# Kernel tuning notes

Hardware: AMD Instinct MI355X
Metric: run time of the kernel (lower is better)

Reference implementation:

```python
"""Hybrid diffusion / flow-matching backbone: 4 layers over [context prefix | latent grid tokens].

Inputs:
  x      (BATCH, SEQ, D_MODEL)      noisy latent tokens, row = t // GRID_W, col = t % GRID_W
  c      (BATCH, D_MODEL)           per-sample conditioning (timestep + pooled condition)
  ctx    (BATCH, CTX_LEN, D_MODEL)  context tokens (un-noised prefix, no grid, no position)
  c_ctx  (D_MODEL,)                 learned constant modulation vector for context tokens
  plus all layer weights (see setup_inputs).
Output:
  (BATCH, SEQ, D_MODEL) latent residual stream after DEPTH layers.

Even layers: FNet-style 2-D Fourier mixing channel groups + grouped-query attention (QK-norm,
2-D axial rotary) as parallel head groups behind one combined input projection and one output
projection. Odd layers: bidirectional multi-scale retention in chunkwise-recurrent form.
Every layer is followed by a dense SwiGLU FFN. All sub-layers are adaLN-modulated.
"""
import jax
import jax.numpy as jnp
from jax import lax

D_MODEL = 2048
BATCH = 8
SEQ = 2048
DEPTH = 4

GRID_W = 64
CTX_LEN = 256
F32 = jnp.float32
EPS = 1e-6
ROPE_BASE = 10000.0
N_MOD = 6
N_EVEN = (DEPTH + 1) // 2
N_ODD = DEPTH // 2

FOURIER_GROUPS = 4
FOURIER_GROUP_DIM = D_MODEL // 16
FOURIER_DIM = FOURIER_GROUPS * FOURIER_GROUP_DIM
ATTN_HEAD_DIM = 128
ATTN_HEADS = (D_MODEL - FOURIER_DIM) // ATTN_HEAD_DIM
ATTN_KV_HEADS = 4
ATTN_GROUP = ATTN_HEADS // ATTN_KV_HEADS
ATTN_Q_BLOCK = 128
EVEN_IN_DIM = FOURIER_DIM + (ATTN_HEADS + 2 * ATTN_KV_HEADS) * ATTN_HEAD_DIM
EVEN_MIX_DIM = FOURIER_DIM + ATTN_HEADS * ATTN_HEAD_DIM

RET_HEADS = 8
RET_QK_DIM = D_MODEL // RET_HEADS
RET_V_DIM = 2 * RET_QK_DIM
RET_CHUNK = 128
ODD_IN_DIM = 2 * RET_HEADS * RET_QK_DIM + 2 * RET_HEADS * RET_V_DIM
ODD_MIX_DIM = RET_HEADS * RET_V_DIM

FFN_DIM = -(-8 * D_MODEL // 768) * 256


def rms_norm(x, eps=EPS):
    xf = x.astype(F32)
    return (xf * lax.rsqrt(jnp.mean(xf * xf, axis=-1, keepdims=True) + eps)).astype(x.dtype)


def modulate(x, shift, scale):
    return rms_norm(x) * (1.0 + scale) + shift


def grid_positions(n_tokens):
    rows = n_tokens // GRID_W
    row = jnp.repeat(jnp.arange(rows, dtype=jnp.int32), GRID_W)
    col = jnp.tile(jnp.arange(GRID_W, dtype=jnp.int32), rows)
    return row, col


def rope_1d(x, pos):
    dp = x.shape[-1]
    inv = ROPE_BASE ** (-jnp.arange(0, dp, 2, dtype=F32) / dp)
    ang = pos.astype(F32)[:, None] * inv[None, :]
    cos = jnp.cos(ang)[None, :, None, :]
    sin = jnp.sin(ang)[None, :, None, :]
    x1, x2 = jnp.split(x.astype(F32), 2, axis=-1)
    return jnp.concatenate([x1 * cos - x2 * sin, x2 * cos + x1 * sin], axis=-1).astype(x.dtype)


def axial_rope(x, row, col):
    half = x.shape[-1] // 2
    return jnp.concatenate([rope_1d(x[..., :half], row), rope_1d(x[..., half:], col)], axis=-1)


def head_rms_norm(x, gain):
    return rms_norm(x) * gain


def fourier_mix(u):
    b, t, _ = u.shape
    uf = u.astype(F32).reshape(b, t, FOURIER_GROUPS, FOURIER_GROUP_DIM)
    y = jnp.fft.fftn(uf, axes=(1, 3), norm='ortho').real
    return y.reshape(b, t, FOURIER_DIM).astype(u.dtype)


def softmax_attend(q, k, v):
    s = jnp.einsum('bqkgd,bskd->bkgqs', q.astype(F32), k.astype(F32)) * (ATTN_HEAD_DIM ** -0.5)
    p = jax.nn.softmax(s, axis=-1)
    return jnp.einsum('bkgqs,bskd->bqkgd', p, v.astype(F32)).astype(q.dtype)


def blocked_attend(q, k, v):
    b, t = q.shape[:2]
    nb = t // ATTN_Q_BLOCK
    qb = jnp.moveaxis(q.reshape(b, nb, ATTN_Q_BLOCK, *q.shape[2:]), 1, 0)
    ob = lax.map(lambda blk: softmax_attend(blk, k, v), qb)
    return jnp.moveaxis(ob, 0, 1).reshape(q.shape)


def split_even(p):
    b, t, _ = p.shape
    hq = ATTN_HEADS * ATTN_HEAD_DIM
    hkv = ATTN_KV_HEADS * ATTN_HEAD_DIM
    f, q, k, v = jnp.split(p, [FOURIER_DIM, FOURIER_DIM + hq, FOURIER_DIM + hq + hkv], axis=-1)
    return (f, q.reshape(b, t, ATTN_HEADS, ATTN_HEAD_DIM),
            k.reshape(b, t, ATTN_KV_HEADS, ATTN_HEAD_DIM),
            v.reshape(b, t, ATTN_KV_HEADS, ATTN_HEAD_DIM))


def group_heads(q):
    b, t = q.shape[:2]
    return q.reshape(b, t, ATTN_KV_HEADS, ATTN_GROUP, ATTN_HEAD_DIM)


def fourier_gqa_mixer(u_ctx, u_lat, w_in, w_out, q_gain, k_gain, need_ctx):
    b, n_lat, _ = u_lat.shape
    row, col = grid_positions(n_lat)
    f_c, q_c, k_c, v_c = split_even(u_ctx @ w_in)
    f_l, q_l, k_l, v_l = split_even(u_lat @ w_in)
    k_c = head_rms_norm(k_c, k_gain)
    k_l = axial_rope(head_rms_norm(k_l, k_gain), row, col)
    q_l = axial_rope(head_rms_norm(q_l, q_gain), row, col)
    k_all = jnp.concatenate([k_l, k_c], axis=1)
    v_all = jnp.concatenate([v_l, v_c], axis=1)
    a_l = blocked_attend(group_heads(q_l), k_all, v_all).reshape(b, n_lat, -1)
    o_l = jnp.concatenate([fourier_mix(f_l), a_l], axis=-1) @ w_out
    o_c = None
    if need_ctx:
        q_c = head_rms_norm(q_c, q_gain)
        a_c = softmax_attend(group_heads(q_c), k_c, v_c).reshape(b, u_ctx.shape[1], -1)
        o_c = jnp.concatenate([fourier_mix(f_c), a_c], axis=-1) @ w_out
    return o_c, o_l


def retention_scan(q, k, v, log_gamma, init_state, strict):
    b, h, t, _ = q.shape
    dv = v.shape[-1]
    n = t // RET_CHUNK
    idx = jnp.arange(RET_CHUNK, dtype=F32)
    diff = idx[:, None] - idx[None, :]
    lg = log_gamma.astype(F32)[:, None, None]
    mask = diff > 0 if strict else diff >= 0
    inner_decay = jnp.where(mask, jnp.exp(jnp.maximum(diff, 0.0) * lg), 0.0)
    q_decay = jnp.exp((idx + 1.0) * lg[:, :, 0])[..., None]
    k_decay = jnp.exp((RET_CHUNK - 1.0 - idx) * lg[:, :, 0])[..., None]
    chunk_decay = jnp.exp(RET_CHUNK * lg)

    def to_chunks(a):
        return jnp.moveaxis(a.reshape(b, h, n, RET_CHUNK, a.shape[-1]), 2, 0)

    def step(state, inp):
        qc, kc, vc = inp
        scores = jnp.einsum('bhid,bhjd->bhij', qc, kc) * inner_decay
        out = (jnp.einsum('bhij,bhje->bhie', scores, vc)
               + jnp.einsum('bhid,bhde->bhie', qc * q_decay, state))
        state = state * chunk_decay + jnp.einsum('bhjd,bhje->bhde', kc * k_decay, vc)
        return state, out

    final, out = lax.scan(step, init_state, (to_chunks(q), to_chunks(k), to_chunks(v)))
    return jnp.moveaxis(out, 0, 2).reshape(b, h, t, dv), final


def bidir_retention(q, k, v, lg_fwd, lg_bwd, init_fwd, init_bwd):
    o_f, s_f = retention_scan(q, k, v, lg_fwd, init_fwd, False)
    flip = lambda a: jnp.flip(a, axis=2)
    o_b, s_b = retention_scan(flip(q), flip(k), flip(v), lg_bwd, init_bwd, True)
    return o_f + flip(o_b), s_f, s_b


def split_odd(p):
    b, t, _ = p.shape
    dqk = RET_HEADS * RET_QK_DIM
    dvv = RET_HEADS * RET_V_DIM
    q, k, v, g = jnp.split(p, [dqk, 2 * dqk, 2 * dqk + dvv], axis=-1)
    return (q.reshape(b, t, RET_HEADS, RET_QK_DIM), k.reshape(b, t, RET_HEADS, RET_QK_DIM),
            v.reshape(b, t, RET_HEADS, RET_V_DIM), g)


def retention_mixer(u_ctx, u_lat, w_in, w_out, lg_fwd, lg_bwd, need_ctx):
    b, n_lat, _ = u_lat.shape
    row, col = grid_positions(n_lat)
    q_c, k_c, v_c, g_c = split_odd(u_ctx @ w_in)
    q_l, k_l, v_l, g_l = split_odd(u_lat @ w_in)
    q_l = axial_rope(q_l, row, col)
    k_l = axial_rope(k_l, row, col)
    bhtd = lambda a: jnp.swapaxes(a, 1, 2).astype(F32)
    k_scale = RET_QK_DIM ** -0.5
    zero = jnp.zeros((b, RET_HEADS, RET_QK_DIM, RET_V_DIM), F32)
    o_c, s_f, s_b = bidir_retention(bhtd(q_c), bhtd(k_c) * k_scale, bhtd(v_c), lg_fwd, lg_bwd, zero, zero)
    o_l, _, _ = bidir_retention(bhtd(q_l), bhtd(k_l) * k_scale, bhtd(v_l), lg_fwd, lg_bwd, s_f, s_b)

    def finish(o, g):
        t = o.shape[2]
        o = rms_norm(jnp.swapaxes(o, 1, 2)).reshape(b, t, ODD_MIX_DIM).astype(g.dtype)
        return (jax.nn.silu(g) * o) @ w_out

    out_l = finish(o_l, g_l)
    out_c = finish(o_c, g_c) if need_ctx else None
    return out_c, out_l


def swiglu(u, w_in, w_out):
    gate, up = jnp.split(u @ w_in, 2, axis=-1)
    return (jax.nn.silu(gate) * up) @ w_out


def setup_inputs(seed: int = 0) -> dict:
    key = jax.random.key(seed)
    ks = jax.random.split(key, 17)

    def dense(k, shape, fan_in):
        return jax.random.normal(k, shape, F32) * (fan_in ** -0.5)

    ret_base = jnp.log1p(-jnp.exp2(-5.0 - jnp.arange(RET_HEADS, dtype=F32)))
    return {
        'x': jax.random.normal(ks[0], (BATCH, SEQ, D_MODEL), F32),
        'c': jax.random.normal(ks[1], (BATCH, D_MODEL), F32),
        'ctx': jax.random.normal(ks[2], (BATCH, CTX_LEN, D_MODEL), F32),
        'c_ctx': jax.random.normal(ks[3], (D_MODEL,), F32),
        'w_mod': dense(ks[4], (DEPTH, D_MODEL, N_MOD * D_MODEL), D_MODEL),
        'b_mod': 0.01 * jax.random.normal(ks[5], (DEPTH, N_MOD * D_MODEL), F32),
        'w_in_even': dense(ks[6], (N_EVEN, D_MODEL, EVEN_IN_DIM), D_MODEL),
        'w_out_even': dense(ks[7], (N_EVEN, EVEN_MIX_DIM, D_MODEL), EVEN_MIX_DIM),
        'q_gain_even': 1.0 + 0.02 * jax.random.normal(ks[8], (N_EVEN, ATTN_HEAD_DIM), F32),
        'k_gain_even': 1.0 + 0.02 * jax.random.normal(ks[9], (N_EVEN, ATTN_HEAD_DIM), F32),
        'w_in_odd': dense(ks[10], (N_ODD, D_MODEL, ODD_IN_DIM), D_MODEL),
        'w_out_odd': dense(ks[11], (N_ODD, ODD_MIX_DIM, D_MODEL), ODD_MIX_DIM),
        'log_decay_fwd': ret_base[None] * (1.0 + 0.05 * jax.random.normal(ks[12], (N_ODD, RET_HEADS), F32)),
        'log_decay_bwd': ret_base[None] * (1.0 + 0.05 * jax.random.normal(ks[13], (N_ODD, RET_HEADS), F32)),
        'w_ffn_in': dense(ks[14], (DEPTH, D_MODEL, 2 * FFN_DIM), D_MODEL),
        'w_ffn_out': dense(ks[15], (DEPTH, FFN_DIM, D_MODEL), FFN_DIM),
    }


def reference(x, c, ctx, c_ctx, w_mod, b_mod, w_in_even, w_out_even, q_gain_even, k_gain_even,
              w_in_odd, w_out_odd, log_decay_fwd, log_decay_bwd, w_ffn_in, w_ffn_out):
    h_lat, h_ctx = x, ctx
    cond_lat = jax.nn.silu(c)
    cond_ctx = jax.nn.silu(c_ctx)[None]
    for i in range(DEPTH):
        need_ctx = i < DEPTH - 1
        mod_l = (cond_lat @ w_mod[i] + b_mod[i])[:, None, :]
        mod_c = (cond_ctx @ w_mod[i] + b_mod[i])[:, None, :]
        sh1, sc1, g1, sh2, sc2, g2 = jnp.split(mod_l, N_MOD, axis=-1)
        csh1, csc1, cg1, csh2, csc2, cg2 = jnp.split(mod_c, N_MOD, axis=-1)
        u_l = modulate(h_lat, sh1, sc1)
        u_c = modulate(h_ctx, csh1, csc1)
        j = i // 2
        if i % 2 == 0:
            o_c, o_l = fourier_gqa_mixer(u_c, u_l, w_in_even[j], w_out_even[j],
                                         q_gain_even[j], k_gain_even[j], need_ctx)
        else:
            o_c, o_l = retention_mixer(u_c, u_l, w_in_odd[j], w_out_odd[j],
                                       log_decay_fwd[j], log_decay_bwd[j], need_ctx)
        h_lat = h_lat + g1 * o_l
        h_lat = h_lat + g2 * swiglu(modulate(h_lat, sh2, sc2), w_ffn_in[i], w_ffn_out[i])
        if need_ctx:
            h_ctx = h_ctx + cg1 * o_c
            h_ctx = h_ctx + cg2 * swiglu(modulate(h_ctx, csh2, csc2), w_ffn_in[i], w_ffn_out[i])
    return h_lat
```

## Files before the change

### kernel.hip

```cpp
#include <hip/hip_runtime.h>
#include <cstdio>
#include <cstdint>
#include <cmath>
#ifndef WGM_SET
#define WGM_SET 8
#endif
namespace pg8 {
#define PG8_LAS __attribute__((address_space(3)))
typedef unsigned short bf16_t;
typedef short bf16x8 __attribute__((ext_vector_type(8)));
typedef float f32x4 __attribute__((ext_vector_type(4)));
typedef unsigned u32x4 __attribute__((ext_vector_type(4)));
constexpr int BM = 256, BK = 64, HALF = 128, HTB = HALF * BK * 2  , STAGE_BYTES = 8 * HTB, NXCD = 8, WGM = WGM_SET;

__host__ __device__ __forceinline__ int lds_byte(int r, int c) { const int st = (r >> 4) * 2 + (c >> 5), rr = r & 15, cc = c & 31, ob = rr * 64 + cc * 2; return st * 1024 + (ob ^ (((ob >> 9) & 1) << 5)); }
__host__ __device__ __forceinline__ void stage_rc(int b, int& R, int& C) { const int st = b / 1024, sb = b % 1024, swz = sb ^ (((sb >> 9) & 1) << 5); R = (st >> 1) * 16 + swz / 64; C = (st & 1) * 32 + (swz % 64) / 2; }
__host__ __device__ __forceinline__ int perm32(int rho) { const int n = rho >> 4, i = rho & 15; return 8 * (i >> 2) + 4 * n + (i & 3); }

struct Unit { int pm, pn, kt0, nkt, split; };
struct Gemm { const bf16_t* A; const bf16_t* Bt; int M, N, K; };

#ifndef WGM_WIDE
#define WGM_WIDE WGM
#endif
// ... 937 lines not shown
    f32x4 st[2][8];
#pragma unroll
    for (int a = 0; a < 2; ++a)
#pragma unroll
        for (int e = 0; e < 8; ++e) st[a][e] = (f32x4){0.f, 0.f, 0.f, 0.f};
    const int kr = tid >> 5, vr = tid >> 4;
    const float cd = __builtin_amdgcn_exp2f(64.0f * lg2);
    v4u kreg[4], qreg[4], vreg[2];
#define RET_ROWBASE(n) (dir == 0 ? (b * TPB + ((n) < 4 ? SEQ + 64 * (n) : 64 * (n) - CTXL)) : (b * TPB + ((n) < 4 ? SEQ + 255 - 64 * (n) : 2303 - 64 * (n))))
#define RET_LOAD(n) do { const int rb_ = RET_ROWBASE(n), sg_ = dir == 0 ? 1 : -1; \
        _Pragma("unroll") for (int x = 0; x < 4; ++x) { const size_t ro_ = (size_t)(rb_ + sg_ * (kr + 16 * x)) * OIN; kreg[x] = *(const GAS v4u*)(Pk + ro_); qreg[x] = *(const GAS v4u*)(Pq + ro_); } \
        _Pragma("unroll") for (int x = 0; x < 2; ++x) vreg[x] = *(const GAS v4u*)(Pv + (size_t)(rb_ + sg_ * (vr + 32 * x)) * OIN); } while (0)
    RET_LOAD(0);
    for (int n = 0; n < 36; ++n) {
        const int rowbase = RET_ROWBASE(n), sgn = dir == 0 ? 1 : -1;
#pragma unroll
        for (int x = 0; x < 4; ++x) { *(LAS v4u*)(lds + K_OFF + (kr + 16 * x) * K_LD + (tid & 31) * 16) = kreg[x]; *(LAS v4u*)(lds + Q_OFF + (kr + 16 * x) * Q_LD + (tid & 31) * 16) = qreg[x]; }
#pragma unroll
        for (int x = 0; x < 2; ++x) { const float kd = __builtin_amdgcn_exp2f((float)(63 - (vr + 32 * x)) * lg2); const v4u r = vreg[x];
            *(LAS v4u*)(lds + V_OFF + (vr + 32 * x) * V_LD + (tid & 15) * 16) = (v4u){pk2(bflo(r.x) * kd, bfhi(r.x) * kd), pk2(bflo(r.y) * kd, bfhi(r.y) * kd), pk2(bflo(r.z) * kd, bfhi(r.z) * kd), pk2(bflo(r.w) * kd, bfhi(r.w) * kd)}; }
        RET_BAR();
#if RET_EARLY_LOAD
        if (n + 1 < 36) RET_LOAD(n + 1);
#endif
        float lg2v = lg2; int gl = g, cl = c; asm volatile("" : "+v"(lg2v), "+v"(gl), "+v"(cl));
#define RD_Q(s)    lds16(lds + Q_OFF + (16 * wi + c) * Q_LD + (32 * (s) + 8 * g) * 2)
#define RD_K(jt, s) lds16(lds + K_OFF + (16 * (jt) + c) * K_LD + (32 * (s) + 8 * g) * 2)
#define RD_ST(et, s) lds16(lds + ST_OFF + (64 * we + 16 * (et) + c) * ST_LD + (32 * (s) + 8 * g) * 2)
        f32x4 sT[4], O[4];
#pragma unroll
        for (int jt = 0; jt < 4; ++jt) { sT[jt] = (f32x4){0.f, 0.f, 0.f, 0.f}; O[jt] = (f32x4){0.f, 0.f, 0.f, 0.f}; }
        {
            bf16x8 qc = RD_Q(0), qn = qc, kf[4], sf[4];
#pragma unroll
            for (int jt = 0; jt < 4; ++jt) kf[jt] = RD_K(jt, 0);
#pragma unroll
            for (int s = 0; s < 8; ++s) {
#pragma unroll
                for (int et = 0; et < 4; ++et) sf[et] = RD_ST(et, s);
                RET_SB();
#pragma unroll
                for (int jt = 0; jt < 4; ++jt) sT[jt] = __builtin_amdgcn_mfma_f32_16x16x32_bf16(kf[jt], qc, sT[jt], 0, 0, 0);
                RET_SB();
                if (s < 7) { qn = RD_Q(s + 1);
#pragma unroll
                    for (int jt = 0; jt < 4; ++jt) kf[jt] = RD_K(jt, s + 1); }
                RET_SB();
#pragma unroll
                for (int et = 0; et < 4; ++et) O[et] = __builtin_amdgcn_mfma_f32_16x16x32_bf16(qc, sf[et], O[et], 0, 0, 0);
                RET_SB();
                qc = qn;
            }
        }
        s16x4 vlo[4][2], vhi[4][2];
#pragma unroll
        for (int et = 0; et < 4; ++et)
#pragma unroll
            for (int s2 = 0; s2 < 2; ++s2) { const LAS unsigned char* vp = lds + V_OFF + (32 * s2 + 4 * g + q4) * V_LD + (64 * we + 16 * et + 4 * p4) * 2; vlo[et][s2] = ldstr(vp); vhi[et][s2] = ldstr(vp + 16 * V_LD); }
        RET_SB();
#pragma unroll
        for (int et = 0; et < 4; ++et) O[et] = O[et] * cd;
        bf16x8 pA[2];
#pragma unroll
        for (int s2 = 0; s2 < 2; ++s2) { float v[8];
#pragma unroll
            for (int jj = 0; jj < 8; ++jj) { const int jt = 2 * s2 + (jj >> 2), r = jj & 3, diff = (16 * wi + cl) - (16 * jt + 4 * gl + r);
                const bool keep = dir == 0 ? diff >= 0 : diff > 0;
                v[jj] = keep ? sT[jt][r] : 0.f; }
            pA[s2] = pack8(v); }
        RET_SB();
        s16x4 klo[2][2], khi[2][2];
#pragma unroll
        for (int s2 = 0; s2 < 2; ++s2)
#pragma unroll
            for (int dt = 0; dt < 2; ++dt) { const LAS unsigned char* kp = lds + K_OFF + (32 * s2 + 4 * g + q4) * K_LD + (32 * w + 8 * p4 + 4 * dt) * 2; klo[s2][dt] = ldstr(kp); khi[s2][dt] = ldstr(kp + 16 * K_LD); }
        RET_SB();
#pragma unroll
        for (int et = 0; et < 4; ++et)
#pragma unroll
            for (int s2 = 0; s2 < 2; ++s2) O[et] = __builtin_amdgcn_mfma_f32_16x16x32_bf16(pA[s2], cat8(vlo[et][s2], vhi[et][s2]), O[et], 0, 0, 0);
        RET_SB();
#define RD_V4(it) cat8(ldstr(lds + V_OFF + (32 * ((it) >> 3) + 4 * g + q4) * V_LD + (16 * ((it) & 7) + 4 * p4) * 2), ldstr(lds + V_OFF + (32 * ((it) >> 3) + 4 * g + q4 + 16) * V_LD + (16 * ((it) & 7) + 4 * p4) * 2))
        bf16x8 vbc = RD_V4(0), vbn = vbc;
        RET_SB();
#pragma unroll
        for (int a = 0; a < 2; ++a)
#pragma unroll
            for (int e = 0; e < 8; ++e) st[a][e] *= cd;
        bf16x8 ka[2][2];
#pragma unroll
        for (int s2 = 0; s2 < 2; ++s2)
#pragma unroll
            for (int dt = 0; dt < 2; ++dt) ka[s2][dt] = cat8(klo[s2][dt], khi[s2][dt]);
        { bf16* ob = Oo + (size_t)(dir == 0 ? rowbase : rowbase - 63) * OMIX;
#pragma unroll
            for (int r = 0; r < 4; ++r) { const int i = 16 * wi + 4 * g + r; const float rf = __builtin_amdgcn_exp2f((float)(16 * wi + 4 * gl + r - 63) * lg2v);
                const unsigned off = (unsigned)(dir == 0 ? i : 63 - i) * OMIX;
#pragma unroll
                for (int et = 0; et < 4; ++et) ob[off + 16 * et] = (bf16)(pk2(O[et][r] * rf, 0.f) & 0xffffu); } }
        RET_SB();
#pragma unroll
        for (int it = 0; it < 16; ++it) {
            if (it < 15) vbn = RD_V4(it + 1);
            RET_SB();
            st[0][it & 7] = __builtin_amdgcn_mfma_f32_16x16x32_bf16(ka[it >> 3][0], vbc, st[0][it & 7], 0, 0, 0);
            st[1][it & 7] = __builtin_amdgcn_mfma_f32_16x16x32_bf16(ka[it >> 3][1], vbc, st[1][it & 7], 0, 0, 0);
            RET_SB();
            vbc = vbn;
        }
#undef RD_Q
#undef RD_K
#undef RD_ST
#undef RD_V4
        RET_BAR();
        if (n + 1 < 36) {
#pragma unroll
            for (int et = 0; et < 8; ++et)
                *(LAS v4u*)(lds + ST_OFF + (16 * et + c) * ST_LD + (32 * w + 8 * g) * 2) = (v4u){pk2(st[0][et][0], st[0][et][1]), pk2(st[0][et][2], st[0][et][3]), pk2(st[1][et][0], st[1][et][1]), pk2(st[1][et][2], st[1][et][3])};
        }
    }
#undef RET_LOAD
#undef RET_ROWBASE
}

__device__ __forceinline__ void ret_item_spec(LAS unsigned char* lds, const bf16* P, bf16* Odir, int b, int h, int dir, int es, float lg, int noctx) {
    int tid = threadIdx.x; asm volatile("" : "+v"(tid));
    const int w = __builtin_amdgcn_readfirstlane(tid >> 6), lane = tid & 63, g = lane >> 4, c = lane & 15, q4 = c >> 2, p4 = c & 3;
    const float lg2 = lg * 1.4426950408889634f;
    const bf16* Pq = P + h * 256 + (tid & 31) * 8; const bf16* Pk = Pq + 2048; const bf16* Pv = P + 4096 + h * 512 + es * 128 + (tid & 15) * 8;
    { unsigned z_ = 0u; asm volatile("" : "+v"(z_));
      for (int i = tid; i < 128 * ST_LD / 16; i += NWAVES * 64) *(LAS v4u*)(lds + ST_OFF + i * 16) = (v4u){z_, z_, z_, z_}; }
    const int kr = (tid & 255) >> 5, vr = (tid & 255) >> 4;
    const float cd = __builtin_amdgcn_exp2f(64.0f * lg2);
#define RET_ROWBASE(n) (dir == 0 ? (b * TPB + ((n) < 4 ? SEQ + 64 * (n) : 64 * (n) - CTXL)) : (b * TPB + ((n) < 4 ? SEQ + 255 - 64 * (n) : 2303 - 64 * (n))))
#define RET_LOADA(n) do { const int rb_ = RET_ROWBASE(n), sg_ = dir == 0 ? 1 : -1; \
        _Pragma("unroll") for (int x = 0; x < 8; ++x) { const size_t ro_ = (size_t)(rb_ + sg_ * (kr + 8 * x)) * OIN; kreg[x] = *(const GAS v4u*)(Pk + ro_); qreg[x] = *(const GAS v4u*)(Pq + ro_); } } while (0)
#define RET_STAGEA() do { \
        _Pragma("unroll") for (int x = 0; x < 8; ++x) { *(LAS v4u*)(lds + K_OFF + (kr + 8 * x) * K_LD + (tid & 31) * 16) = kreg[x]; *(LAS v4u*)(lds + Q_OFF + (kr + 8 * x) * Q_LD + (tid & 31) * 16) = qreg[x]; } } while (0)
#define RET_LOADB(n) do { const int rb_ = RET_ROWBASE(n), sg_ = dir == 0 ? 1 : -1; \
        _Pragma("unroll") for (int x = 0; x < 4; ++x) vreg[x] = *(const GAS v4u*)(Pv + (size_t)(rb_ + sg_ * (vr + 16 * x)) * OIN); } while (0)
#define RET_STAGEB() do { \
        _Pragma("unroll") for (int x = 0; x < 4; ++x) { const float kd = __builtin_amdgcn_exp2f((float)(63 - (vr + 16 * x)) * lg2); const v4u r = vreg[x]; \
            *(LAS v4u*)(lds + V_OFF + (vr + 16 * x) * V_LD + (tid & 15) * 16) = (v4u){pk2(bflo(r.x) * kd, bfhi(r.x) * kd), pk2(bflo(r.y) * kd, bfhi(r.y) * kd), pk2(bflo(r.z) * kd, bfhi(r.z) * kd), pk2(bflo(r.w) * kd, bfhi(r.w) * kd)}; } } while (0)
    if (w < 4) {
        const int wa = w;
        bf16* Oo = Odir + h * 512 + es * 128 + c;
        v4u kreg[8], qreg[8];
        RET_LOADA(0);
        for (int n = 0; n < 36; ++n) {
            const int rowbase = RET_ROWBASE(n);
            RET_STAGEA();
            RET_BAR();
            if (n + 1 < 36) RET_LOADA(n + 1);
            if (!(noctx && n < 4)) {
            float lg2v = lg2; int gl = g, cl = c; asm volatile("" : "+v"(lg2v), "+v"(gl), "+v"(cl));
#define RD_Q(s)    lds16(lds + Q_OFF + (16 * wa + c) * Q_LD + (32 * (s) + 8 * g) * 2)
#define RD_K(jt, s) lds16(lds + K_OFF + (16 * (jt) + c) * K_LD + (32 * (s) + 8 * g) * 2)
#define RD_ST(et, s) lds16(lds + ST_OFF + (16 * (et) + c) * ST_LD + (32 * (s) + 8 * g) * 2)
            f32x4 sT[4], O[8];
#pragma unroll
            for (int jt = 0; jt < 4; ++jt) sT[jt] = (f32x4){0.f, 0.f, 0.f, 0.f};
#pragma unroll
            for (int et = 0; et < 8; ++et) O[et] = (f32x4){0.f, 0.f, 0.f, 0.f};
            {
                bf16x8 q0 = RD_Q(0), q1, k0[4], k1[4], sf[8];
#pragma unroll
                for (int jt = 0; jt < 4; ++jt) k0[jt] = RD_K(jt, 0);
#pragma unroll
                for (int s = 0; s < 8; s += 2) {
                    q1 = RD_Q(s + 1);
#pragma unroll
                    for (int jt = 0; jt < 4; ++jt) k1[jt] = RD_K(jt, s + 1);
#pragma unroll
                    for (int et = 0; et < 8; ++et) sf[et] = RD_ST(et, s);
                    RET_SB();
#pragma unroll
                    for (int jt = 0; jt < 4; ++jt) sT[jt] = __builtin_amdgcn_mfma_f32_16x16x32_bf16(k0[jt], q0, sT[jt], 0, 0, 0);
                    RET_SB();
#pragma unroll
                    for (int et = 0; et < 8; ++et) O[et] = __builtin_amdgcn_mfma_f32_16x16x32_bf16(q0, sf[et], O[et], 0, 0, 0);
                    RET_SB();
                    if (s + 2 < 8) { q0 = RD_Q(s + 2);
#pragma unroll
                        for (int jt = 0; jt < 4; ++jt) k0[jt] = RD_K(jt, s + 2); }
#pragma unroll
                    for (int et = 0; et < 8; ++et) sf[et] = RD_ST(et, s + 1);
                    RET_SB();
#pragma unroll
                    for (int jt = 0; jt < 4; ++jt) sT[jt] = __builtin_amdgcn_mfma_f32_16x16x32_bf16(k1[jt], q1, sT[jt], 0, 0, 0);
                    RET_SB();
#pragma unroll
                    for (int et = 0; et < 8; ++et) O[et] = __builtin_amdgcn_mfma_f32_16x16x32_bf16(q1, sf[et], O[et], 0, 0, 0);
                    RET_SB();
                }
            }
#pragma unroll
            for (int et = 0; et < 8; ++et) O[et] = O[et] * cd;
            bf16x8 pA[2];
#pragma unroll
            for (int s2 = 0; s2 < 2; ++s2) { float v[8];
#pragma unroll
                for (int jj = 0; jj < 8; ++jj) { const int jt = 2 * s2 + (jj >> 2), r = jj & 3, diff = (16 * wa + cl) - (16 * jt + 4 * gl + r);
                    const bool keep = dir == 0 ? diff >= 0 : diff > 0;
                    v[jj] = keep ? sT[jt][r] : 0.f; }
                pA[s2] = pack8(v); }
            RET_SB();
            {
#define RD_VA(et, s2) cat8(ldstr(lds + V_OFF + (32 * (s2) + 4 * g + q4) * V_LD + (16 * (et) + 4 * p4) * 2), ldstr(lds + V_OFF + (32 * (s2) + 4 * g + q4 + 16) * V_LD + (16 * (et) + 4 * p4) * 2))
                bf16x8 va[2][2], vb[2][2];
#pragma unroll
                for (int q = 0; q < 2; ++q) { va[q][0] = RD_VA(q, 0); va[q][1] = RD_VA(q, 1); }
#pragma unroll
                for (int et = 0; et < 8; et += 4) {
#pragma unroll
                    for (int q = 0; q < 2; ++q) { vb[q][0] = RD_VA(et + 2 + q, 0); vb[q][1] = RD_VA(et + 2 + q, 1); }
                    RET_SB();
#pragma unroll
                    for (int q = 0; q < 2; ++q) { O[et + q] = __builtin_amdgcn_mfma_f32_16x16x32_bf16(pA[0], va[q][0], O[et + q], 0, 0, 0); O[et + q] = __builtin_amdgcn_mfma_f32_16x16x32_bf16(pA[1], va[q][1], O[et + q], 0, 0, 0); }
                    RET_SB();
                    if (et + 4 < 8) {
#pragma unroll
                        for (int q = 0; q < 2; ++q) { va[q][0] = RD_VA(et + 4 + q, 0); va[q][1] = RD_VA(et + 4 + q, 1); } }
                    RET_SB();
#pragma unroll
                    for (int q = 0; q < 2; ++q) { O[et + 2 + q] = __builtin_amdgcn_mfma_f32_16x16x32_bf16(pA[0], vb[q][0], O[et + 2 + q], 0, 0, 0); O[et + 2 + q] = __builtin_amdgcn_mfma_f32_16x16x32_bf16(pA[1], vb[q][1], O[et + 2 + q], 0, 0, 0); }
                    RET_SB();
                }
#undef RD_VA
            }
            {
                bf16* ob = Oo + (size_t)(dir == 0 ? rowbase : rowbase - 63) * OMIX;
#pragma unroll
                for (int r = 0; r < 4; ++r) { const int i = 16 * wa + 4 * g + r; const float rf = __builtin_amdgcn_exp2f((float)(16 * wa + 4 * gl + r - 63) * lg2v);
                    const unsigned off = (unsigned)(dir == 0 ? i : 63 - i) * OMIX;
#pragma unroll
                    for (int et = 0; et < 8; ++et) ob[off + 16 * et] = (bf16)(pk2(O[et][r] * rf, 0.f) & 0xffffu); }
            }
#undef RD_Q
#undef RD_K
#undef RD_ST
            }
            RET_BAR();
        }
    } else {
        const int wb = w - 4;
        v4u vreg[4];
        RET_LOADB(0);
        f32x4 st[2][2][8];
#pragma unroll
        for (int a = 0; a < 2; ++a)
#pragma unroll
            for (int d = 0; d < 2; ++d)
#pragma unroll
                for (int e = 0; e < 8; ++e) st[a][d][e] = (f32x4){0.f, 0.f, 0.f, 0.f};
        for (int n = 0; n < 36; ++n) {
            RET_STAGEB();
            RET_BAR();
            if (n + 1 < 36) RET_LOADB(n + 1);
            bf16x8 ka[2][2][2];
#pragma unroll
            for (int s2 = 0; s2 < 2; ++s2)
#pragma unroll
                for (int dp = 0; dp < 2; ++dp)
#pragma unroll
                    for (int dt = 0; dt < 2; ++dt) { const LAS unsigned char* kp = lds + K_OFF + (32 * s2 + 4 * g + q4) * K_LD + (64 * wb + 32 * dp + 8 * p4 + 4 * dt) * 2; ka[s2][dp][dt] = cat8(ldstr(kp), ldstr(kp + 16 * K_LD)); }
#define RD_V4(it) cat8(ldstr(lds + V_OFF + (32 * ((it) >> 3) + 4 * g + q4) * V_LD + (16 * ((it) & 7) + 4 * p4) * 2), ldstr(lds + V_OFF + (32 * ((it) >> 3) + 4 * g + q4 + 16) * V_LD + (16 * ((it) & 7) + 4 * p4) * 2))
            bf16x8 vbc = RD_V4(0), vbn = vbc;
            RET_SB();
#pragma unroll
            for (int a = 0; a < 2; ++a)
#pragma unroll
                for (int d = 0; d < 2; ++d)
#pragma unroll
                    for (int e = 0; e < 8; ++e) st[a][d][e] *= cd;
            RET_SB();
#pragma unroll
            for (int it = 0; it < 16; ++it) {
                if (it < 15) vbn = RD_V4(it + 1);
                RET_SB();
#pragma unroll
                for (int dp = 0; dp < 2; ++dp)
#pragma unroll
                    for (int dt = 0; dt < 2; ++dt) st[dp][dt][it & 7] = __builtin_amdgcn_mfma_f32_16x16x32_bf16(ka[it >> 3][dp][dt], vbc, st[dp][dt][it & 7], 0, 0, 0);
                RET_SB();
                vbc = vbn;
            }
#undef RD_V4
            RET_BAR();
            if (n + 1 < 36) {
#pragma unroll
                for (int dp = 0; dp < 2; ++dp)
#pragma unroll
                    for (int et = 0; et < 8; ++et)
                        *(LAS v4u*)(lds + ST_OFF + (16 * et + c) * ST_LD + (64 * wb + 32 * dp + 8 * g) * 2) = (v4u){pk2(st[dp][0][et][0], st[dp][0][et][1]), pk2(st[dp][0][et][2], st[dp][0][et][3]), pk2(st[dp][1][et][0], st[dp][1][et][1]), pk2(st[dp][1][et][2], st[dp][1][et][3])};
            }
        }
    }
#undef RET_LOADA
#undef RET_STAGEA
#undef RET_LOADB
#undef RET_STAGEB
#undef RET_ROWBASE
}
}
__device__ __forceinline__ void ph_retention(Frame& F, const Args& A, int j2, int noctx) {
    for (int item = F.vcu; item < 512; item += F.G) {
        const int es = item & 3, dir = (item >> 2) & 1, h = (item >> 3) & 7, b = item >> 6;
        const float lg = (dir ? IN_LDB(F) : IN_LDF(F))[j2 * 8 + h];
#ifndef RET_SPEC
#define RET_SPEC 1
#endif
#if RET_SPEC
        ret::ret_item_spec(F.lds + RING_OFF, WSB(F, WS_P), dir ? WSB(F, WS_OB) : WSB(F, WS_OF), b, h, dir, es, lg, noctx);
#else
        ret::ret_item(F.lds + RING_OFF, WSB(F, WS_P), dir ? WSB(F, WS_OB) : WSB(F, WS_OF), b, h, dir, es, lg);
#endif
    }
}
__global__ void __launch_bounds__(NWAVES * 64, 2) dit_fwd(Args args) {
    extern __shared__ __attribute__((aligned(16))) unsigned char lds[];
    Frame F0;
    F0.lds = (LAS unsigned char*)lds;
    F0.MISC = (volatile LAS unsigned*)(F0.lds + MISC_OFF);
    F0.wave = __builtin_amdgcn_readfirstlane((int)threadIdx.x >> 6);
    F0.G = gridDim.x; { const int bx = blockIdx.x; F0.vcu = (F0.G % 8 == 0) ? (bx % 8) * (F0.G / 8) + bx / 8 : bx; }
    F0.ws = (GAS unsigned char*)args.ws; F0.out = (GAS float*)args.out;
    F0.ctl = (gu32*)(F0.ws + WS_CTL);
    for (int u = threadIdx.x; u < (LDS_BYTES - LDSCTL_OFF) / 4; u += NWAVES * 64) ((LAS unsigned*)(F0.lds + LDSCTL_OFF))[u] = 0u;
    __syncthreads();
    XcdBarrier bar; bar.bar = (unsigned*)(F0.ctl + CW_BAR); bar.x = 0; bar.st = nullptr;
    if (MK_N_LAUNCHES == 1) bar = xcd_barrier_post((unsigned*)(F0.ctl + CW_BAR), F0.MISC + 8);
    const int lo = args.ph_lo, hi = args.ph_hi;
#ifndef LATE_F_FIN
#define LATE_F_FIN 0
#endif
#ifndef LATE_F_EVEN
#define LATE_F_EVEN 15
#endif
#ifndef LATE_F_ODD
#define LATE_F_ODD 30
#endif
#ifndef RESID_G
#define RESID_G 0
#endif
#ifndef GEMM_SP2
#define GEMM_SP2 true
#endif
#ifndef GEMM_ALIGN
#define GEMM_ALIGN true
#endif
#ifndef PROBE_BAR2
#define PROBE_BAR2 0
#endif
#ifndef SPLITK
#define SPLITK 0
#endif
#ifndef SITE_MASK
#define SITE_MASK 0xffffffffu
#endif
#define SITE(n) (((SITE_MASK) >> (n)) & 1u)
#define IN(k) (lo <= (k) && (k) < hi)
#define SEAM(k) do { if ((k) + 1 < hi) { if (MK_N_LAUNCHES == 1) { XcdBarrier bv_ = bar; asm volatile("" : "+s"(bv_.bar)); xcd_barrier(bv_); if (PROBE_BAR2) { XcdBarrier bw_ = bar; asm volatile("" : "+s"(bw_.bar)); xcd_barrier(bw_); } } } } while (0)
#define LAUNDER(Fv) Frame Fv = F0; asm volatile("" : "+s"(Fv.ws), "+s"(Fv.out), "+s"(Fv.G), "+s"(Fv.vcu), "+s"(Fv.wave), "+s"(cid))
#define GEMM_CALL1(EPI, g_, S_, E_) pg8::gemm_phase<EPI, pg8::TokOrder, GEMM_ALIGN, GEMM_SP2>(F.lds + RING_OFF, g_, S_, E_)
#ifdef PROBE_GEMM_STORE2
#define GEMM_CALL(EPI, g_, S_, E_) do { for (int rep_ = 0; rep_ < 2; ++rep_) { GEMM_CALL1(EPI, g_, S_, E_); __syncthreads(); } } while (0)
#else
#define GEMM_CALL(EPI, g_, S_, E_) GEMM_CALL1(EPI, g_, S_, E_)
#endif
#ifdef PROBE_GEMM_RESID2
#define GEMM_CALLR(g_, S_, E_) do { pg8::EpiResid E2_ = E_; for (int rep_ = 0; rep_ < 2; ++rep_) { E2_.dry = rep_; GEMM_CALL1(pg8::EpiResid, g_, S_, E2_); __syncthreads(); } } while (0)
#else
#define GEMM_CALLR(g_, S_, E_) GEMM_CALL1(pg8::EpiResid, g_, S_, E_)
#endif
    int cid = (int)blockIdx.x;

    if (SITE(0) && IN(0)) { LAUNDER(F); ph_prologue(F, args);
#ifdef PROBE_PRO2
        __syncthreads(); { LAUNDER(F2); ph_prologue(F2, args); }
#endif
        SEAM(0); }
    for (int L = 0; L < 4; ++L) {
        const int pb = 1 + 9 * L, j2 = L >> 1, even = !(L & 1), last = (L == 3);
        if (SITE(1) && IN(pb + 0)) { LAUNDER(F); ph_modulate(F, args, L, 0, 0, SPLITK && L >= 1, L == 0);
#ifdef PROBE_MOD2
            { LAUNDER(F2); ph_modulate(F2, args, L, 0, 0, 0, L == 0); }
#endif
            SEAM(pb + 0); }
        if (SITE(2) && IN(pb + 1)) { LAUNDER(F);
            const int N = even ? EIN : OIN;
            pg8::Gemm g{WSB(F, WS_XN), even ? WSB(F, WS_W_INE) + (size_t)j2 * EIN * DM : WSB(F, WS_W_INO) + (size_t)j2 * OIN * DM, MROWS, N, DM};
            pg8::TokOrder S; if (last) S.init2(MLAT, N, DM, F.G, cid, 1, 0, 1); else S.init2(MROWS, N, DM, F.G, cid, 0, 0);
            pg8::EpiStore E{WSB(F, WS_P), N, even ? 0 : 3, WSF(F, WS_ROPE_O)};
            GEMM_CALL(pg8::EpiStore, g, S, E);
            SEAM(pb + 1);
        }
        if (even) {
            if (SITE(3) && IN(pb + 2)) { LAUNDER(F); ph_qk_even(F, args, j2); SEAM(pb + 2); }
            if (IN(pb + 3)) {
                if (SITE(4)) { LAUNDER(F); pg8::Gemm g{WSB(F, WS_WTL), WSB(F, WS_FT), 4096, 4096, 2048}; pg8::TokOrder S; S.init2(4096, 4096, 2048, F.G, cid, 0, 0); pg8::EpiStore E{WSB(F, WS_Z), 1024, 1, nullptr}; GEMM_CALL(pg8::EpiStore, g, S, E); }
                if (SITE(14)) { LAUNDER(F); pg8::Gemm g{WSB(F, WS_WTC), WSB(F, WS_FTC), 512, 4096, 256}; pg8::TokOrder S; S.init2(512, 4096, 256, F.G, cid, 0, 0); pg8::EpiStore E{WSB(F, WS_Z), 1024, 2, nullptr}; GEMM_CALL(pg8::EpiStore, g, S, E); }
                if (SITE(5)) { LAUNDER(F); ph_attention(F, args, j2); }
#ifdef PROBE_ATT2
                { LAUNDER(F); ph_attention(F, args, j2); }
#endif
                SEAM(pb + 3);
            }
            if (SITE(6) && IN(pb + 4)) { LAUNDER(F);
                pg8::Gemm g{WSB(F, WS_Z), WSB(F, WS_CB), MROWS, 512, 1024}; pg8::TokOrder S; S.init2(MROWS, 512, 1024, F.G, cid, 0, 0); pg8::EpiStore E{WSB(F, WS_MIX), DM, 0, nullptr};
                GEMM_CALL(pg8::EpiStore, g, S, E);
                SEAM(pb + 4);
            }
        } else {
            if (SITE(8) && IN(pb + 3)) { LAUNDER(F); ph_retention(F, args, j2, last);
#ifdef PROBE_RET2
                { LAUNDER(F2); ph_retention(F2, args, j2, last); }
#endif
                SEAM(pb + 3); }
            if (SITE(9) && IN(pb + 4)) { LAUNDER(F); ph_comb(F, last);
#ifdef PROBE_COMB2
                { LAUNDER(F2); ph_comb(F2, last, 1); }
#endif
                SEAM(pb + 4); }
        }
        if (SITE(10) && IN(pb + 5)) { LAUNDER(F); const float* gates = WSF(F, WS_MOD) + (size_t)L * NSET * MODW;
            const int K = even ? DM : OMIX, Ml = last ? MLAT : MROWS;
            pg8::Gemm g{even ? WSB(F, WS_MIX) : WSB(F, WS_OF), even ? WSB(F, WS_W_OUTE) + (size_t)j2 * DM * DM : WSB(F, WS_W_OUTO) + (size_t)j2 * DM * OMIX, Ml, DM, K};
            pg8::TokOrder S; S.init2(Ml, DM, K, F.G, cid, last, SPLITK && L > 0, 0, last ? 0 : RESID_G);
            pg8::EpiResid E{WSF(F, WS_H), gates, 2 * DM, nullptr, WSF(F, WS_DELTA), 0, L == 0 ? (const float*)(const GAS float*)args.in[0] : nullptr, (const float*)(const GAS float*)args.in[2]};
            GEMM_CALLR(g, S, E);
#if LATE_CONV
            if (!last && cid >= S.rem && S.rem > 0) { const int cnt = conv_layer_count(L + 1), c0 = (cnt * LATE_F_FIN) / 100, c1 = c0 + (cnt * (even ? LATE_F_EVEN : LATE_F_ODD)) / 100;
                conv_in_tail(F, args, L + 1, c0, c1, cid - S.rem, F.G - S.rem); }
#endif
            SEAM(pb + 5);
        }
        if (SITE(11) && IN(pb + 6)) { LAUNDER(F); ph_modulate(F, args, L, 1, last, SPLITK && !last && L > 0, 0);
#ifdef PROBE_MOD2
            { LAUNDER(F2); ph_modulate(F2, args, L, 1, last, 0, 0); }
#endif
            SEAM(pb + 6); }
        if (SITE(12) && IN(pb + 7)) { LAUNDER(F);
            const int Ml = last ? MLAT : MROWS;
            pg8::Gemm g{WSB(F, WS_XN), WSB(F, WS_W_FIN) + (size_t)L * FFN2 * DM, Ml, FFN2, DM};
            pg8::TokOrder S; S.init2(Ml, FFN2, DM, F.G, cid, last, 0);
            pg8::EpiSwiglu E{WSB(F, WS_P), FFN};
            GEMM_CALL(pg8::EpiSwiglu, g, S, E);
#if LATE_CONV
            if (!last && LATE_F_FIN > 0 && cid >= S.rem && S.rem > 0) { const int cnt = conv_layer_count(L + 1), c0 = (cnt * LATE_F_FIN) / 100;
                conv_in_tail(F, args, L + 1, 0, c0, cid - S.rem, F.G - S.rem); }
#endif
            SEAM(pb + 7);
        }
        if (SITE(13) && IN(pb + 8)) { LAUNDER(F); const float* gates = WSF(F, WS_MOD) + (size_t)L * NSET * MODW;
            const int Ml = last ? MLAT : MROWS;
            pg8::Gemm g{WSB(F, WS_P), WSB(F, WS_W_FOUT) + (size_t)L * DM * FFN, Ml, DM, FFN};
            pg8::TokOrder S; S.init2(Ml, DM, FFN, F.G, cid, last, SPLITK, 0, last ? 0 : RESID_G);
            pg8::EpiResid E{WSF(F, WS_H), gates, 5 * DM, last ? (float*)F.out : nullptr, WSF(F, WS_DELTA), 0, nullptr, nullptr};
            GEMM_CALLR(g, S, E);
#if LATE_CONV
            if (!last && cid >= S.rem && S.rem > 0) { const int cnt = conv_layer_count(L + 1), c1 = (cnt * LATE_F_FIN) / 100 + (cnt * (even ? LATE_F_EVEN : LATE_F_ODD)) / 100;
                conv_in_tail(F, args, L + 1, c1, cnt, cid - S.rem, F.G - S.rem); }
#endif
            SEAM(pb + 8);
        }
    }
#undef IN
#undef SEAM
#undef LAUNDER
#undef GEMM_CALL
}

extern "C" void kernel_launch(void* const* d_in, const int* in_sizes, int n_in, void* d_out, int out_size, void* d_ws, size_t ws_size, hipStream_t stream) {
    static int grid = 0;
    if (grid == 0) {
        if (n_in != 16 || out_size != MLAT * DM || ws_size < WS_END) { fprintf(stderr, "kernel_launch: unexpected shapes: n_in %d out %d ws %zu (need %zu)\n", n_in, out_size, ws_size, (size_t)WS_END); grid = -1; return; }
        int dev = 0, cus = 0, per_cu = 0;
        if (hipGetDevice(&dev) != hipSuccess || hipDeviceGetAttribute(&cus, hipDeviceAttributeMultiprocessorCount, dev) != hipSuccess) { fprintf(stderr, "kernel_launch: device query failed\n"); grid = -1; return; }
        if (hipFuncSetAttribute((const void*)dit_fwd, hipFuncAttributeMaxDynamicSharedMemorySize, LDS_BYTES) != hipSuccess) { fprintf(stderr, "kernel_launch: hipFuncSetAttribute failed\n"); grid = -1; return; }
        if (hipOccupancyMaxActiveBlocksPerMultiprocessor(&per_cu, (const void*)dit_fwd, NWAVES * 64, LDS_BYTES) != hipSuccess || per_cu < 1)
            fprintf(stderr, "kernel_launch: note: occupancy query reports %d workgroups per CU\n", per_cu);
        (void)hipGetLastError();
        grid = cus;
    }
    if (grid < 0) return;
    if (hipMemsetAsync((char*)d_ws + WS_CTL, 0, CTL_ZERO_BYTES, stream) != hipSuccess) { fprintf(stderr, "kernel_launch: memset failed\n"); return; }
    Args a{};
    for (int i = 0; i < 16; ++i) a.in[i] = (const float*)d_in[i];
    a.out = (float*)d_out; a.ws = (unsigned char*)d_ws;
#if MK_N_LAUNCHES == 1
    a.ph_lo = 0; a.ph_hi = N_PHASES;
    hipLaunchKernelGGL(dit_fwd, dim3(grid), dim3(NWAVES * 64), LDS_BYTES, stream, a);
#else
    for (int p = 0; p < N_PHASES; ++p) { a.ph_lo = p; a.ph_hi = p + 1; hipLaunchKernelGGL(dit_fwd, dim3(grid), dim3(NWAVES * 64), LDS_BYTES, stream, a); }
#endif
    const hipError_t le = hipPeekAtLastError();
    if (le != hipSuccess) fprintf(stderr, "kernel_launch: launch failed: %s\n", hipGetErrorName(le));
}
```

Baseline: 9.446 ms.

## Keep retention chunk state in registers with warp-specialized score and state waves

Adds a new retention item kernel, selected by default, that splits the workgroup into two roles. Four waves load Q/K/V and compute masked intra-chunk scores into an LDS tile. The other four waves keep the recurrent KV state in registers across all 36 chunks, so the state no longer has to be written back to LDS every chunk, and they compute the cross-chunk and intra-chunk outputs. The aim is to cut LDS state traffic and overlap score computation with state updates. In exchange, the state waves carry a much larger register footprint, which may cause spills under the two-workgroups-per-CU launch bound.

```diff
diff --git a/kernel.hip b/kernel.hip
--- a/kernel.hip
+++ b/kernel.hip
@@ -1263,15 +1263,194 @@
 #undef RET_STAGEB
 #undef RET_ROWBASE
 }
+
+constexpr int S_OFF = ST_OFF, S_LD = 144;
+static_assert(S_OFF + 64 * S_LD <= Q_OFF, "retention score image");
+__device__ __forceinline__ void ret_item_regst(LAS unsigned char* lds, const bf16* P, bf16* Odir, int b, int h, int dir, int es, float lg, int noctx) {
+    int tid = threadIdx.x; asm volatile("" : "+v"(tid));
+    const int w = __builtin_amdgcn_readfirstlane(tid >> 6), lane = tid & 63, g = lane >> 4, c = lane & 15, q4 = c >> 2, p4 = c & 3;
+    const float lg2 = lg * 1.4426950408889634f;
+    const bf16* Pq = P + h * 256 + (tid & 31) * 8; const bf16* Pk = Pq + 2048; const bf16* Pv = P + 4096 + h * 512 + es * 128 + (tid & 15) * 8;
+    const int kr = (tid & 255) >> 5, vr = (tid & 255) >> 4;
+    const float cd = __builtin_amdgcn_exp2f(64.0f * lg2);
+#define RET_ROWBASE(n) (dir == 0 ? (b * TPB + ((n) < 4 ? SEQ + 64 * (n) : 64 * (n) - CTXL)) : (b * TPB + ((n) < 4 ? SEQ + 255 - 64 * (n) : 2303 - 64 * (n))))
+#define RET_LOADA(n) do { const int rb_ = RET_ROWBASE(n), sg_ = dir == 0 ? 1 : -1; \
+        _Pragma("unroll") for (int x = 0; x < 8; ++x) { const size_t ro_ = (size_t)(rb_ + sg_ * (kr + 8 * x)) * OIN; kreg[x] = *(const GAS v4u*)(Pk + ro_); qreg[x] = *(const GAS v4u*)(Pq + ro_); } } while (0)
+#define RET_STAGEA() do { \
+        _Pragma("unroll") for (int x = 0; x < 8; ++x) { *(LAS v4u*)(lds + K_OFF + (kr + 8 * x) * K_LD + (tid & 31) * 16) = kreg[x]; *(LAS v4u*)(lds + Q_OFF + (kr + 8 * x) * Q_LD + (tid & 31) * 16) = qreg[x]; } } while (0)
+#define RET_LOADB(n) do { const int rb_ = RET_ROWBASE(n), sg_ = dir == 0 ? 1 : -1; \
+        _Pragma("unroll") for (int x = 0; x < 4; ++x) vreg[x] = *(const GAS v4u*)(Pv + (size_t)(rb_ + sg_ * (vr + 16 * x)) * OIN); } while (0)
+#define RET_STAGEB() do { \
+        _Pragma("unroll") for (int x = 0; x < 4; ++x) { const float kd = __builtin_amdgcn_exp2f((float)(63 - (vr + 16 * x)) * lg2); const v4u r = vreg[x]; \
+            *(LAS v4u*)(lds + V_OFF + (vr + 16 * x) * V_LD + (tid & 15) * 16) = (v4u){pk2(bflo(r.x) * kd, bfhi(r.x) * kd), pk2(bflo(r.y) * kd, bfhi(r.y) * kd), pk2(bflo(r.z) * kd, bfhi(r.z) * kd), pk2(bflo(r.w) * kd, bfhi(r.w) * kd)}; } } while (0)
+    RET_BAR();
+    if (w < 4) {
+        const int wa = w;
+        v4u kreg[8], qreg[8], vreg[4];
+        RET_LOADA(0); RET_LOADB(0);
+        for (int n = 0; n < 36; ++n) {
+            RET_STAGEA(); RET_STAGEB();
+            RET_BAR();
+            if (n + 1 < 36) { RET_LOADA(n + 1); RET_LOADB(n + 1); }
+            if (!(noctx && n < 4)) {
+                int gl = g, cl = c; asm volatile("" : "+v"(gl), "+v"(cl));
+#define RD_Q(s)    lds16(lds + Q_OFF + (16 * wa + c) * Q_LD + (32 * (s) + 8 * g) * 2)
+#define RD_K(jt, s) lds16(lds + K_OFF + (16 * (jt) + c) * K_LD + (32 * (s) + 8 * g) * 2)
+                f32x4 sT[4];
+#pragma unroll
+                for (int jt = 0; jt < 4; ++jt) sT[jt] = (f32x4){0.f, 0.f, 0.f, 0.f};
+                bf16x8 q0 = RD_Q(0), q1, k0[4], k1[4];
+#pragma unroll
+                for (int jt = 0; jt < 4; ++jt) k0[jt] = RD_K(jt, 0);
+#pragma unroll
+                for (int s = 0; s < 8; s += 2) {
+                    q1 = RD_Q(s + 1);
+#pragma unroll
+                    for (int jt = 0; jt < 4; ++jt) k1[jt] = RD_K(jt, s + 1);
+                    RET_SB();
+#pragma unroll
+                    for (int jt = 0; jt < 4; ++jt) sT[jt] = __builtin_amdgcn_mfma_f32_16x16x32_bf16(k0[jt], q0, sT[jt], 0, 0, 0);
+                    RET_SB();
+                    if (s + 2 < 8) { q0 = RD_Q(s + 2);
+#pragma unroll
+                        for (int jt = 0; jt < 4; ++jt) k0[jt] = RD_K(jt, s + 2); }
+                    RET_SB();
+#pragma unroll
+                    for (int jt = 0; jt < 4; ++jt) sT[jt] = __builtin_amdgcn_mfma_f32_16x16x32_bf16(k1[jt], q1, sT[jt], 0, 0, 0);
+                    RET_SB();
+                }
+#undef RD_Q
+#undef RD_K
+#pragma unroll
+                for (int jt = 0; jt < 4; ++jt) { float v[4];
+#pragma unroll
+                    for (int r = 0; r < 4; ++r) { const int diff = (16 * wa + cl) - (16 * jt + 4 * gl + r); const bool keep = dir == 0 ? diff >= 0 : diff > 0; v[r] = keep ? sT[jt][r] : 0.f; }
+                    *(LAS v2u*)(lds + S_OFF + (16 * wa + c) * S_LD + (16 * jt + 4 * g) * 2) = (v2u){pk2(v[0], v[1]), pk2(v[2], v[3])}; }
+            }
+            RET_BAR();
+        }
+    } else {
+        const int wb = w - 4;
+        bf16* Oo = Odir + h * 512 + es * 128 + 32 * wb + 4 * g;
+        f32x4 st[8][2][2];
+#pragma unroll
+        for (int a = 0; a < 8; ++a)
+#pragma unroll
+            for (int d = 0; d < 2; ++d)
+#pragma unroll
+                for (int e = 0; e < 2; ++e) st[a][d][e] = (f32x4){0.f, 0.f, 0.f, 0.f};
+        for (int n = 0; n < 36; ++n) {
+            const int rowbase = RET_ROWBASE(n);
+            const bool doO = !(noctx && n < 4);
+            RET_BAR();
+            f32x4 OT[2][4];
+#pragma unroll
+            for (int et = 0; et < 2; ++et)
+#pragma unroll
+                for (int it = 0; it < 4; ++it) OT[et][it] = (f32x4){0.f, 0.f, 0.f, 0.f};
+            if (doO) {
+#define RD_QB(it, dq) lds16(lds + Q_OFF + (16 * (it) + c) * Q_LD + (32 * (dq) + 8 * g) * 2)
+                bf16x8 qf[4], qn[4];
+#pragma unroll
+                for (int it = 0; it < 4; ++it) { qf[it] = RD_QB(it, 0); qn[it] = qf[it]; }
+#pragma unroll
+                for (int dq = 0; dq < 8; ++dq) {
+                    if (dq + 1 < 8) {
+#pragma unroll
+                        for (int it = 0; it < 4; ++it) qn[it] = RD_QB(it, dq + 1); }
+                    bf16x8 sa[2];
+#pragma unroll
+                    for (int et = 0; et < 2; ++et) { const v4u pw = {pk2(st[dq][0][et][0], st[dq][0][et][1]), pk2(st[dq][0][et][2], st[dq][0][et][3]), pk2(st[dq][1][et][0], st[dq][1][et][1]), pk2(st[dq][1][et][2], st[dq][1][et][3])};
+                        sa[et] = __builtin_bit_cast(bf16x8, pw); }
+                    RET_SB();
+#pragma unroll
+                    for (int it = 0; it < 4; ++it) { OT[0][it] = __builtin_amdgcn_mfma_f32_16x16x32_bf16(sa[0], qf[it], OT[0][it], 0, 0, 0); OT[1][it] = __builtin_amdgcn_mfma_f32_16x16x32_bf16(sa[1], qf[it], OT[1][it], 0, 0, 0); }
+                    RET_SB();
+#pragma unroll
+                    for (int it = 0; it < 4; ++it) qf[it] = qn[it];
+                }
+#undef RD_QB
+#pragma unroll
+                for (int et = 0; et < 2; ++et)
+#pragma unroll
+                    for (int it = 0; it < 4; ++it) OT[et][it] = OT[et][it] * cd;
+            }
+            bf16x8 vb[2][2];
+#pragma unroll
+            for (int s2 = 0; s2 < 2; ++s2)
+#pragma unroll
+                for (int et = 0; et < 2; ++et) { const LAS unsigned char* vp = lds + V_OFF + (32 * s2 + 4 * g + q4) * V_LD + (32 * wb + 16 * et + 4 * p4) * 2; vb[s2][et] = cat8(ldstr(vp), ldstr(vp + 16 * V_LD)); }
+#define RD_KA(s2, dq, dt) cat8(ldstr(lds + K_OFF + (32 * (s2) + 4 * g + q4) * K_LD + (32 * (dq) + 8 * p4 + 4 * (dt)) * 2), ldstr(lds + K_OFF + (32 * (s2) + 4 * g + q4 + 16) * K_LD + (32 * (dq) + 8 * p4 + 4 * (dt)) * 2))
+            bf16x8 kc[2][2], kn[2][2];
+#pragma unroll
+            for (int dt = 0; dt < 2; ++dt)
+#pragma unroll
+                for (int s2 = 0; s2 < 2; ++s2) { kc[dt][s2] = RD_KA(s2, 0, dt); kn[dt][s2] = kc[dt][s2]; }
+            RET_SB();
+#pragma unroll
+            for (int dq = 0; dq < 8; ++dq) {
+                if (dq + 1 < 8) {
+#pragma unroll
+                    for (int dt = 0; dt < 2; ++dt)
+#pragma unroll
+                        for (int s2 = 0; s2 < 2; ++s2) kn[dt][s2] = RD_KA(s2, dq + 1, dt); }
+#pragma unroll
+                for (int dt = 0; dt < 2; ++dt)
+#pragma unroll
+                    for (int et = 0; et < 2; ++et) st[dq][dt][et] = st[dq][dt][et] * cd;
+                RET_SB();
+#pragma unroll
+                for (int s2 = 0; s2 < 2; ++s2)
+#pragma unroll
+                    for (int dt = 0; dt < 2; ++dt)
+#pragma unroll
+                        for (int et = 0; et < 2; ++et) st[dq][dt][et] = __builtin_amdgcn_mfma_f32_16x16x32_bf16(kc[dt][s2], vb[s2][et], st[dq][dt][et], 0, 0, 0);
+                RET_SB();
+#pragma unroll
+                for (int dt = 0; dt < 2; ++dt)
+#pragma unroll
+                    for (int s2 = 0; s2 < 2; ++s2) kc[dt][s2] = kn[dt][s2];
+            }
+#undef RD_KA
+            RET_BAR();
+            if (doO) {
+                float lg2v = lg2; int cl = c; asm volatile("" : "+v"(lg2v), "+v"(cl));
+#pragma unroll
+                for (int it = 0; it < 4; ++it) {
+                    bf16x8 sf[2];
+#pragma unroll
+                    for (int s2 = 0; s2 < 2; ++s2) { const LAS unsigned char* sp = lds + S_OFF + (16 * it + c) * S_LD + (32 * s2 + 4 * g) * 2; const v2u lo = *(const LAS v2u*)sp, hi = *(const LAS v2u*)(sp + 32);
+                        const v4u pw = {lo.x, lo.y, hi.x, hi.y}; sf[s2] = __builtin_bit_cast(bf16x8, pw); }
+#pragma unroll
+                    for (int s2 = 0; s2 < 2; ++s2)
+#pragma unroll
+                        for (int et = 0; et < 2; ++et) OT[et][it] = __builtin_amdgcn_mfma_f32_16x16x32_bf16(vb[s2][et], sf[s2], OT[et][it], 0, 0, 0);
+                }
+#pragma unroll
+                for (int it = 0; it < 4; ++it) { const int i = 16 * it + c; const float rf = __builtin_amdgcn_exp2f((float)(16 * it + cl - 63) * lg2v);
+                    bf16* ob = Oo + (size_t)(dir == 0 ? rowbase + i : rowbase - i) * OMIX;
+#pragma unroll
+                    for (int et = 0; et < 2; ++et) *(GAS v2u*)(ob + 16 * et) = (v2u){pk2(OT[et][it][0] * rf, OT[et][it][1] * rf), pk2(OT[et][it][2] * rf, OT[et][it][3] * rf)}; }
+            }
+        }
+    }
+#undef RET_LOADA
+#undef RET_STAGEA
+#undef RET_LOADB
+#undef RET_STAGEB
+#undef RET_ROWBASE
+}
 }
 __device__ __forceinline__ void ph_retention(Frame& F, const Args& A, int j2, int noctx) {
     for (int item = F.vcu; item < 512; item += F.G) {
         const int es = item & 3, dir = (item >> 2) & 1, h = (item >> 3) & 7, b = item >> 6;
         const float lg = (dir ? IN_LDB(F) : IN_LDF(F))[j2 * 8 + h];
 #ifndef RET_SPEC
-#define RET_SPEC 1
-#endif
-#if RET_SPEC
+#define RET_SPEC 2
+#endif
+#if RET_SPEC == 2
+        ret::ret_item_regst(F.lds + RING_OFF, WSB(F, WS_P), dir ? WSB(F, WS_OB) : WSB(F, WS_OF), b, h, dir, es, lg, noctx);
+#elif RET_SPEC
         ret::ret_item_spec(F.lds + RING_OFF, WSB(F, WS_P), dir ? WSB(F, WS_OB) : WSB(F, WS_OF), b, h, dir, es, lg, noctx);
 #else
         ret::ret_item(F.lds + RING_OFF, WSB(F, WS_P), dir ? WSB(F, WS_OB) : WSB(F, WS_OF), b, h, dir, es, lg);
```

Measured after the change: 9.389 ms. Within noise of the previous version (-0.6%).
